# Kernel tuning notes

Measured on AMD Instinct MI355X. Metric: run time of the kernel, lower is better.

Reference implementation:

```python
import jax, jax.numpy as jnp
from jax import lax
import numpy as np

D_MODEL = 1024
BATCH = 4
SEQ = 4096
DEPTH = 1
DEC_BATCH = 32
DEC_SEQ = 32
PAST_LEN = 2048

CHUNK = 64
GDN_HEADS = 4
GDN_DK = 128
GDN_DV = 128
GDN_CONV = 4
ATT_HEADS = 8
ATT_DH = 64
BAND_CHUNKS = 8
WINDOW = BAND_CHUNKS * CHUNK
MAX_REL = 128
D_FF = 2816
FFN_CONV = 3
EPS = 1e-6

GDN_QKV = GDN_HEADS * (2 * GDN_DK + GDN_DV)
GDN_Z = GDN_HEADS * GDN_DV
ATT_W = ATT_HEADS * ATT_DH
MIX_WIDTH = GDN_HEADS * GDN_DV + ATT_W
IN_COLS = GDN_QKV + GDN_Z + 2 * GDN_HEADS + 3 * ATT_W


def rmsnorm(x, w):
    xf = x.astype(jnp.float32)
    y = xf * lax.rsqrt(jnp.mean(xf * xf, axis=-1, keepdims=True) + EPS)
    return (y * w.astype(jnp.float32)).astype(x.dtype)


def l2norm(x):
    xf = x.astype(jnp.float32)
    return xf * lax.rsqrt(jnp.sum(xf * xf, axis=-1, keepdims=True) + EPS)


def causal_dwconv(x, prev, w):
    width = w.shape[0]
    t = x.shape[1]
    xp = jnp.concatenate([prev.astype(x.dtype), x], axis=1)
    out = sum(xp[:, i:i + t] * w[i].astype(x.dtype) for i in range(width))
    return out, xp[:, xp.shape[1] - (width - 1):]


def gated_delta_chunked(q, k, v, g, beta, s0, chunk):
    B, T, H, DK = q.shape
    DV = v.shape[-1]
    N = T // chunk
    f32 = jnp.float32

    def blocks(a):
        a = a.astype(f32).reshape((B, N, chunk) + a.shape[2:])
        return jnp.moveaxis(a, (1, 3), (0, 2))

    q = blocks(q) * (DK ** -0.5)
    k = blocks(k)
    v = blocks(v)
    g = blocks(g)
    beta = blocks(beta)
    G = jnp.cumsum(g, axis=-1)
    incl = jnp.tril(jnp.ones((chunk, chunk), bool))
    strict = jnp.tril(jnp.ones((chunk, chunk), bool), k=-1)
    diff = G[..., :, None] - G[..., None, :]
    gam = jnp.where(incl, jnp.exp(jnp.where(incl, diff, 0.0)), 0.0)
    kb = k * beta[..., None]
    a_mat = jnp.where(strict, jnp.einsum('nbhid,nbhjd->nbhij', kb, k) * gam, 0.0)
    eye = jnp.eye(chunk, dtype=f32)
    rhs = jnp.concatenate([v * beta[..., None], kb * jnp.exp(G)[..., None]], axis=-1)
    sol = lax.linalg.triangular_solve(eye + a_mat, rhs, left_side=True, lower=True, unit_diagonal=True)
    u_blk, w_blk = sol[..., :DV], sol[..., DV:]
    qk = jnp.where(incl, jnp.einsum('nbhid,nbhjd->nbhij', q, k) * gam, 0.0)
    qg = q * jnp.exp(G)[..., None]
    kg = k * jnp.exp(G[..., -1:] - G)[..., None]
    decay_last = jnp.exp(G[..., -1])

    def step(S, xs):
        qg_c, kg_c, u_c, w_c, qk_c, dl = xs
        v_new = u_c - jnp.einsum('bhck,bhkv->bhcv', w_c, S)
        o = jnp.einsum('bhck,bhkv->bhcv', qg_c, S) + jnp.einsum('bhij,bhjv->bhiv', qk_c, v_new)
        S = S * dl[..., None, None] + jnp.einsum('bhck,bhcv->bhkv', kg_c, v_new)
        return S, o

    S, o = lax.scan(step, s0.astype(f32), (qg, kg, u_blk, w_blk, qk, decay_last))
    o = jnp.moveaxis(o, (0, 2), (1, 3)).reshape(B, T, H, DV)
    return o, S


def gated_deltanet(qkv, z, b_raw, a_raw, conv_prev, s0, conv_w, a_log, dt_bias, norm_w, chunk):
    B, T, _ = qkv.shape
    qkv, conv_state = causal_dwconv(qkv, conv_prev, conv_w)
    qkv = jax.nn.silu(qkv)
    q, k, v = jnp.split(qkv, [GDN_HEADS * GDN_DK, 2 * GDN_HEADS * GDN_DK], axis=-1)
    q = l2norm(q.reshape(B, T, GDN_HEADS, GDN_DK))
    k = l2norm(k.reshape(B, T, GDN_HEADS, GDN_DK))
    v = v.reshape(B, T, GDN_HEADS, GDN_DV)
    beta = jax.nn.sigmoid(b_raw.astype(jnp.float32))
    g = -jnp.exp(a_log.astype(jnp.float32)) * jax.nn.softplus(a_raw.astype(jnp.float32) + dt_bias.astype(jnp.float32))
    o, S = gated_delta_chunked(q, k, v, g, beta, s0, chunk)
    o = rmsnorm(o.astype(qkv.dtype), norm_w) * jax.nn.silu(z.reshape(B, T, GDN_HEADS, GDN_DV))
    return o.reshape(B, T, GDN_Z), S.astype(s0.dtype), conv_state


def rel_bias_lookup(table, rel):
    idx = jnp.clip(rel, -MAX_REL, MAX_REL) + MAX_REL
    return table[:, idx].astype(jnp.float32)


def band_attention_prompt(q, k, v, table):
    B, T, H, DH = q.shape
    N = T // CHUNK
    nb = BAND_CHUNKS + 1
    qc = q.reshape(B, N, CHUNK, H, DH)
    pad = jnp.zeros((B, WINDOW, H, DH), k.dtype)
    kc = jnp.concatenate([pad, k], axis=1).reshape(B, N + BAND_CHUNKS, CHUNK, H, DH)
    vc = jnp.concatenate([pad, v], axis=1).reshape(B, N + BAND_CHUNKS, CHUNK, H, DH)
    kband = jnp.concatenate([kc[:, m:m + N] for m in range(nb)], axis=2)
    vband = jnp.concatenate([vc[:, m:m + N] for m in range(nb)], axis=2)
    s = jnp.einsum('bnqhd,bnkhd->bnhqk', qc, kband).astype(jnp.float32) * (DH ** -0.5)
    rel = WINDOW + jnp.arange(CHUNK)[:, None] - jnp.arange(nb * CHUNK)[None, :]
    s = s + rel_bias_lookup(table, rel)[None, None]
    key_pos = (jnp.arange(N)[:, None] - BAND_CHUNKS) * CHUNK + jnp.arange(nb * CHUNK)[None, :]
    s = jnp.where((key_pos >= 0)[None, :, None, None, :], s, -jnp.inf)
    p = jax.nn.softmax(s, axis=-1).astype(v.dtype)
    o = jnp.einsum('bnhqk,bnkhd->bnqhd', p, vband)
    return o.reshape(B, T, H, DH)


def band_attention_sample(q, k_new, v_new, k_cache, v_cache, table):
    T = q.shape[1]
    lc = k_cache.shape[1]
    kk = jnp.concatenate([k_cache.astype(k_new.dtype), k_new], axis=1)
    vv = jnp.concatenate([v_cache.astype(v_new.dtype), v_new], axis=1)
    s = jnp.einsum('bqhd,bkhd->bhqk', q, kk).astype(jnp.float32) * (ATT_DH ** -0.5)
    rel = lc + jnp.arange(T)[:, None] - jnp.arange(lc + T)[None, :]
    s = s + rel_bias_lookup(table, rel)[None]
    p = jax.nn.softmax(s, axis=-1).astype(vv.dtype)
    return jnp.einsum('bhqk,bkhd->bqhd', p, vv)


def hybrid_layer(x, band_cache, s0, qkv_prev, ffn_prev, gdn_chunk, lw):
    (norm_mix_pre, w_in, qkv_conv_w, a_log, dt_bias, gdn_norm_w, rel_bias,
     attn_norm_w, w_out, norm_mix_post, norm_ffn_pre, w_gate_up, ffn_conv_w,
     ffn_conv_b, w_down, norm_ffn_post) = lw
    B, T, _ = x.shape
    u = rmsnorm(x, norm_mix_pre)
    p = u @ w_in
    c0 = GDN_QKV
    c1 = c0 + GDN_Z
    c2 = c1 + GDN_HEADS
    c3 = c2 + GDN_HEADS
    c4 = c3 + ATT_W
    c5 = c4 + ATT_W
    qkv_a, z_a, b_a, a_a, q_b, k_b, v_b = jnp.split(p, [c0, c1, c2, c3, c4, c5], axis=-1)
    o_a, s_new, qkv_state = gated_deltanet(qkv_a, z_a, b_a, a_a, qkv_prev, s0, qkv_conv_w,
                                           a_log, dt_bias, gdn_norm_w, gdn_chunk)
    q_b = q_b.reshape(B, T, ATT_HEADS, ATT_DH)
    k_b = k_b.reshape(B, T, ATT_HEADS, ATT_DH)
    v_b = v_b.reshape(B, T, ATT_HEADS, ATT_DH)
    if band_cache is None:
        o_b = band_attention_prompt(q_b, k_b, v_b, rel_bias)
        keep = min(WINDOW, T)
        k_rows, v_rows = k_b[:, T - keep:], v_b[:, T - keep:]
    else:
        o_b = band_attention_sample(q_b, k_b, v_b, band_cache[0], band_cache[1], rel_bias)
        k_rows, v_rows = k_b, v_b
    o_b = rmsnorm(o_b, attn_norm_w).reshape(B, T, ATT_W)
    mix = jnp.concatenate([o_a, o_b], axis=-1) @ w_out
    x = x + rmsnorm(mix, norm_mix_post)
    u = rmsnorm(x, norm_ffn_pre)
    gate, up = jnp.split(u @ w_gate_up, 2, axis=-1)
    gate, ffn_state = causal_dwconv(gate, ffn_prev, ffn_conv_w)
    h = jax.nn.gelu(gate + ffn_conv_b.astype(gate.dtype), approximate=True) * up
    x = x + rmsnorm(h @ w_down, norm_ffn_post)
    return x, k_rows, v_rows, s_new, qkv_state, ffn_state


def setup_inputs(seed: int = 0) -> dict:
    key = jax.random.key(seed)
    ks = jax.random.split(key, 32)
    f32 = jnp.float32
    lc = min(WINDOW, PAST_LEN)

    def nrm(k, shape, scale):
        return jax.random.normal(k, shape, f32) * scale

    def gain(k, n):
        return 1.0 + 0.01 * jax.random.normal(k, (DEPTH, n), f32)

    dt = jnp.exp(jax.random.uniform(ks[9], (DEPTH, GDN_HEADS), f32, np.log(0.001), np.log(0.1)))
    return {
        'x_prompt': nrm(ks[0], (BATCH, SEQ, D_MODEL), 1.0),
        'x_sample': nrm(ks[1], (DEC_BATCH, DEC_SEQ, D_MODEL), 1.0),
        'cache_band_k': nrm(ks[2], (DEPTH, DEC_BATCH, lc, ATT_HEADS, ATT_DH), 1.0),
        'cache_band_v': nrm(ks[3], (DEPTH, DEC_BATCH, lc, ATT_HEADS, ATT_DH), 1.0),
        'state_delta': nrm(ks[4], (DEPTH, DEC_BATCH, GDN_HEADS, GDN_DK, GDN_DV), 0.1),
        'state_qkv_conv': nrm(ks[5], (DEPTH, DEC_BATCH, GDN_CONV - 1, GDN_QKV), 1.0),
        'state_ffn_conv': nrm(ks[6], (DEPTH, DEC_BATCH, FFN_CONV - 1, D_FF), 1.0),
        'norm_mix_pre': gain(ks[7], D_MODEL),
        'w_in': nrm(ks[8], (DEPTH, D_MODEL, IN_COLS), D_MODEL ** -0.5),
        'qkv_conv_w': nrm(ks[10], (DEPTH, GDN_CONV, GDN_QKV), GDN_CONV ** -0.5),
        'a_log': jnp.log(jax.random.uniform(ks[11], (DEPTH, GDN_HEADS), f32, 1.0, 16.0)),
        'dt_bias': dt + jnp.log(-jnp.expm1(-dt)),
        'gdn_norm_w': gain(ks[12], GDN_DV),
        'rel_bias': nrm(ks[13], (DEPTH, ATT_HEADS, 2 * MAX_REL + 1), 0.1),
        'attn_norm_w': gain(ks[14], ATT_DH),
        'w_out': nrm(ks[15], (DEPTH, MIX_WIDTH, D_MODEL), MIX_WIDTH ** -0.5),
        'norm_mix_post': gain(ks[16], D_MODEL),
        'norm_ffn_pre': gain(ks[17], D_MODEL),
        'w_gate_up': nrm(ks[18], (DEPTH, D_MODEL, 2 * D_FF), D_MODEL ** -0.5),
        'ffn_conv_w': nrm(ks[19], (DEPTH, FFN_CONV, D_FF), FFN_CONV ** -0.5),
        'ffn_conv_b': nrm(ks[20], (DEPTH, D_FF), 0.01),
        'w_down': nrm(ks[21], (DEPTH, D_FF, D_MODEL), D_FF ** -0.5),
        'norm_ffn_post': gain(ks[22], D_MODEL),
    }


def _stack(outs, i):
    return jnp.stack([o[i] for o in outs], axis=0)


def reference(x_prompt, x_sample, cache_band_k, cache_band_v, state_delta, state_qkv_conv,
              state_ffn_conv, norm_mix_pre, w_in, qkv_conv_w, a_log, dt_bias, gdn_norm_w,
              rel_bias, attn_norm_w, w_out, norm_mix_post, norm_ffn_pre, w_gate_up,
              ffn_conv_w, ffn_conv_b, w_down, norm_ffn_post):
    weights = (norm_mix_pre, w_in, qkv_conv_w, a_log, dt_bias, gdn_norm_w, rel_bias,
               attn_norm_w, w_out, norm_mix_post, norm_ffn_pre, w_gate_up, ffn_conv_w,
               ffn_conv_b, w_down, norm_ffn_post)
    xp, xs = x_prompt, x_sample
    bp = xp.shape[0]
    outs_p, outs_s = [], []
    for l in range(DEPTH):
        lw = tuple(w[l] for w in weights)
        s0_p = jnp.zeros((bp, GDN_HEADS, GDN_DK, GDN_DV), xp.dtype)
        qkv0_p = jnp.zeros((bp, GDN_CONV - 1, GDN_QKV), xp.dtype)
        ffn0_p = jnp.zeros((bp, FFN_CONV - 1, D_FF), xp.dtype)
        xp, kp, vp, sp, cqp, cfp = hybrid_layer(xp, None, s0_p, qkv0_p, ffn0_p, CHUNK, lw)
        xs, ksm, vsm, ssm, cqs, cfs = hybrid_layer(
            xs, (cache_band_k[l], cache_band_v[l]), state_delta[l], state_qkv_conv[l],
            state_ffn_conv[l], xs.shape[1], lw)
        outs_p.append((kp, vp, sp, cqp, cfp))
        outs_s.append((ksm, vsm, ssm, cqs, cfs))
# ... rest of the reference not shown
```

## Files before the change

kernel.hip:

```cpp
#include <hip/hip_runtime.h>
#include <cstdio>
#include <cstdint>
namespace pg8 {
#define PG8_LAS __attribute__((address_space(3)))
typedef unsigned short bf16_t;
typedef short bf16x8 __attribute__((ext_vector_type(8)));
typedef float f32x4 __attribute__((ext_vector_type(4)));
typedef unsigned u32x4 __attribute__((ext_vector_type(4)));
constexpr int BM = 256, BK = 64, HALF = 128, HTB = HALF * BK * 2  , STAGE_BYTES = 8 * HTB, NXCD = 8, WGM = 8;

__host__ __device__ __forceinline__ int lds_byte(int r, int c) { const int st = (r >> 4) * 2 + (c >> 5), rr = r & 15, cc = c & 31, ob = rr * 64 + cc * 2; return st * 1024 + (ob ^ (((ob >> 9) & 1) << 5)); }
__host__ __device__ __forceinline__ void stage_rc(int b, int& R, int& C) { const int st = b / 1024, sb = b % 1024, swz = sb ^ (((sb >> 9) & 1) << 5); R = (st >> 1) * 16 + swz / 64; C = (st & 1) * 32 + (swz % 64) / 2; }
__host__ __device__ __forceinline__ int perm32(int rho) { const int n = rho >> 4, i = rho & 15; return 8 * (i >> 2) + 4 * n + (i & 3); }

struct Unit { int pm, pn, kq; };
struct Gemm { const bf16_t* A; const bf16_t* Bt; int M, N, K, ld; };

struct StaticOrder {
    int nM, nN, nwg, G, c;
    __host__ __device__ void init(int M, int N, int G_, int c_) { nM = M / BM; nN = N / BM; nwg = nM * nN; G = G_; c = c_; }
    __host__ __device__ bool next(int i, Unit& u) const {
        const long L = (long)i * G + c; if (L >= nwg) return false;
        int wgid = (int)L; { const int q = nwg / NXCD, r = nwg % NXCD, xcd = wgid % NXCD, off = wgid / NXCD; wgid = (xcd < r ? xcd * (q + 1) : r * (q + 1) + (xcd - r) * q) + off; }
        const int nig = WGM * nN, gid = wgid / nig, fm = gid * WGM, gsz = (nM - fm) < WGM ? (nM - fm) : WGM;
// ... 467 lines not shown
        for (int i = 0; i < 16; ++i) { float a[16];
#pragma unroll
            for (int j4 = 0; j4 < 4; ++j4) if (4 * j4 < i) { const f32x4 t = *(const LAS f32x4*)(tdp + i * 16 + 4 * j4); a[4 * j4] = t.x; a[4 * j4 + 1] = t.y; a[4 * j4 + 2] = t.z; a[4 * j4 + 3] = t.w; }
            float s0 = (i == c) ? 1.f : 0.f, s1 = 0.f;
#pragma unroll
            for (int j = 0; j < i; ++j) { if (j & 1) s1 = fmaf(-a[j], y[j], s1); else s0 = fmaf(-a[j], y[j], s0); }
            y[i] = s0 + s1;
            const int pc = 8 * (c >> 2) + (c & 3);
            TB[(bb * 16 + i) * 32 + pc] = f2bf(y[i]); TB[(bb * 16 + i) * 32 + pc + 4] = 0; }
    }
    __syncthreads();
    {
        const int cl = lane & 15, q = lane >> 4;
        const f32x4 zero4 = {0.f, 0.f, 0.f, 0.f};
        const LAS unsigned char* amn = (const LAS unsigned char*)AMN + cl * 160 + q * 16;
        const LAS unsigned char* tbp = (const LAS unsigned char*)TB + cl * 64 + q * 16;
#pragma unroll 1
        for (int nt = 0; nt < 2; ++nt) {
            const int col = 32 * wave + 16 * nt + cl;
            f32x4 X[4];
#pragma unroll
            for (int b4 = 0; b4 < 4; ++b4) {
                f32x4 R;
#pragma unroll
                for (int r = 0; r < 4; ++r) R[r] = RHS[(16 * b4 + 4 * q + r) * 256 + col];
                if (b4 == 1) R = MFMA16(*(const LAS bf16x8*)(amn + 16 * 160), pack8(X[0], zero4), R);
                if (b4 == 2) R = MFMA16(*(const LAS bf16x8*)(amn + 32 * 160), pack8(X[0], X[1]), R);
                if (b4 == 3) { R = MFMA16(*(const LAS bf16x8*)(amn + 48 * 160), pack8(X[0], X[1]), R); R = MFMA16(*(const LAS bf16x8*)(amn + 48 * 160 + 64), pack8(X[2], zero4), R); }
                X[b4] = MFMA16(*(const LAS bf16x8*)(tbp + b4 * 16 * 64), pack8(R, zero4), zero4);
            }
            if (wave < 4) {
#pragma unroll
                for (int b4 = 0; b4 < 4; ++b4) *(v2u*)(o_ut + col * 64 + 16 * b4 + 4 * q) = (v2u){pk2(X[b4][0], X[b4][1]), pk2(X[b4][2], X[b4][3])};
            } else { const int pk = kperm(col - 128);
#pragma unroll
                for (int b4 = 0; b4 < 4; ++b4)
#pragma unroll
                    for (int r = 0; r < 4; ++r) o_w[(16 * b4 + 4 * q + r) * 128 + pk] = f2bf(X[b4][r]); }
        }
    }
    __syncthreads();
}

constexpr int SB_W = 0, SB_QG = 18432, SB_KGT = 36864, SB_QK = 57344, SB_UT = 67584, SB_SIZE = 76800;
__device__ __forceinline__ bf16x8 ldfrag(const LAS unsigned char* p) { return *(const LAS bf16x8*)p; }
#define SCAN_BAR() asm volatile("s_waitcnt lgkmcnt(0)\n\ts_barrier" ::: "memory")
__device__ __forceinline__ void scan_half(LAS unsigned char* lds, int half, int nsteps, int nrows, const bf16* gmain, size_t main_stride, const bf16* gqk, size_t qk_stride, const float* DLp,
                                          const float* S0, float* Sout, bf16* MX  , unsigned dumpoff  , gu32* prog, int tid, int lane, int wave) {
    if (wave >= 4) {
        const int lt = tid - 256;
        const unsigned v16 = (unsigned)lt * 16u;
        v4u A[16], B[16];
#define LD_LOAD(R, nn) do { const char* mp_ = (const char*)(gmain + (size_t)(nn) * main_stride); \
            _Pragma("unroll") for (int k = 0; k < 12; ++k) R[k] = *(const v4u*)(mp_ + k * 4096 + v16); \
            _Pragma("unroll") for (int k = 0; k < 2; ++k) R[12 + k] = *(const v4u*)((const char*)(gqk + (size_t)(nn) * qk_stride) + k * 4096 + v16); \
            _Pragma("unroll") for (int k = 0; k < 2; ++k) R[14 + k] = *(const v4u*)(mp_ + 49152 + half * 8192 + k * 4096 + v16); } while (0)
#define LD_WRITE(R, buf) do { LAS unsigned char* bb_ = lds + (buf) * SB_SIZE; \
            _Pragma("unroll") for (int k = 0; k < 12; ++k) { const int a_ = k >> 2, within_ = lt + 256 * (k & 3); \
                const int dst_ = (a_ == 0 ? SB_W + (within_ >> 4) * 288 + (within_ & 15) * 16 : a_ == 1 ? SB_QG + (within_ >> 4) * 288 + (within_ & 15) * 16 : SB_KGT + (within_ >> 3) * 160 + (within_ & 7) * 16); \
                *(LAS v4u*)(bb_ + dst_) = R[k]; } \
            _Pragma("unroll") for (int k = 0; k < 2; ++k) { const int within_ = lt + 256 * k; *(LAS v4u*)(bb_ + SB_QK + (within_ >> 3) * 160 + (within_ & 7) * 16) = R[12 + k]; } \
            _Pragma("unroll") for (int k = 0; k < 2; ++k) { const int within_ = lt + 256 * k; *(LAS v4u*)(bb_ + SB_UT + (within_ >> 3) * 144 + (within_ & 7) * 16) = R[14 + k]; } } while (0)
        LD_LOAD(A, 0);
        if (nsteps > 1) LD_LOAD(B, 1);
        LD_WRITE(A, 0);
        asm volatile("" ::: "memory");
        if (nsteps > 2) LD_LOAD(A, 2);
        SCAN_BAR();
#pragma unroll 1
        for (int n = 0; n < nsteps; n += 2) {
            if (n + 1 < nsteps) { LD_WRITE(B, 1); asm volatile("" ::: "memory"); if (n + 3 < nsteps) LD_LOAD(B, n + 3); SCAN_BAR(); }
            if (n + 2 < nsteps) { LD_WRITE(A, 0); asm volatile("" ::: "memory"); if (n + 4 < nsteps) LD_LOAD(A, n + 4); SCAN_BAR(); }
        }
#undef LD_LOAD
#undef LD_WRITE
    } else {
        const int cl = lane & 15, q = lane >> 4, cw = wave, c0 = 64 * half + 16 * cw;
        f32x4 S[8];
#pragma unroll
        for (int mt = 0; mt < 8; ++mt)
#pragma unroll
            for (int r = 0; r < 4; ++r) S[mt][r] = S0 ? S0[(16 * mt + 4 * q + r) * 128 + c0 + cl] : 0.f;
        const unsigned laneoff = (unsigned)q * (4u * D * 2u) + (unsigned)(c0 + cl) * 2u;
        dumpoff += (unsigned)lane * 2u;
        const int dlbits = (int)__float_as_uint(lane < nsteps ? DLp[lane] : 1.f);
#define SCAN_STEP(n, buf) do { \
        SCAN_BAR();                                            \
        if (prog && tid == 0) __hip_atomic_store(prog, (unsigned)(n) + 1u, RLX_AGENT); \
        const LAS unsigned char* bb_ = lds + (buf) * SB_SIZE; \
        const float dl_ = __uint_as_float(__builtin_amdgcn_readlane(dlbits, (n))); \
        bf16x8 Sb_[4]; \
        _Pragma("unroll") for (int ks = 0; ks < 4; ++ks) Sb_[ks] = pack8(S[2 * ks], S[2 * ks + 1]); \
        f32x4 vn_[4], o_[4]; \
        _Pragma("unroll") for (int mt = 0; mt < 4; ++mt) { \
            f32x4 aw_ = {0.f, 0.f, 0.f, 0.f}, ao_ = {0.f, 0.f, 0.f, 0.f}; \
            const LAS unsigned char* wp_ = bb_ + SB_W + (16 * mt + cl) * 288 + q * 16; const LAS unsigned char* qp_ = bb_ + SB_QG + (16 * mt + cl) * 288 + q * 16; \
            _Pragma("unroll") for (int ks = 0; ks < 4; ++ks) { aw_ = MFMA16(ldfrag(wp_ + ks * 64), Sb_[ks], aw_); ao_ = MFMA16(ldfrag(qp_ + ks * 64), Sb_[ks], ao_); } \
            const v2u uu_ = *(const LAS v2u*)(bb_ + SB_UT + (16 * cw + cl) * 144 + (16 * mt + 4 * q) * 2); \
            vn_[mt] = (f32x4){bflo(uu_.x) - aw_[0], bfhi(uu_.x) - aw_[1], bflo(uu_.y) - aw_[2], bfhi(uu_.y) - aw_[3]}; \
            o_[mt] = ao_; } \
        bf16x8 Vb_[2]; \
        _Pragma("unroll") for (int ks = 0; ks < 2; ++ks) Vb_[ks] = pack8(vn_[2 * ks], vn_[2 * ks + 1]); \
        _Pragma("unroll") for (int mt = 0; mt < 4; ++mt) { const LAS unsigned char* kp_ = bb_ + SB_QK + (16 * mt + cl) * 160 + q * 16; \
            _Pragma("unroll") for (int ks = 0; ks < 2; ++ks) o_[mt] = MFMA16(ldfrag(kp_ + ks * 64), Vb_[ks], o_[mt]); } \
        _Pragma("unroll") for (int mt = 0; mt < 8; ++mt) { S[mt] = S[mt] * dl_; const LAS unsigned char* kp_ = bb_ + SB_KGT + (16 * mt + cl) * 160 + q * 16; \
            _Pragma("unroll") for (int ks = 0; ks < 2; ++ks) S[mt] = MFMA16(ldfrag(kp_ + ks * 64), Vb_[ks], S[mt]); } \
        _Pragma("unroll") for (int mt = 0; mt < 4; ++mt) _Pragma("unroll") for (int r = 0; r < 4; ++r) { const int row_ = 16 * mt + 4 * q + r; \
            const unsigned off_ = (row_ < nrows) ? (unsigned)(n) * (64u * D * 2u) + (unsigned)(16 * mt + r) * (D * 2u) + laneoff : dumpoff; \
            *(bf16*)((char*)MX + off_) = f2bf(o_[mt][r]); } \
    } while (0)
#pragma unroll 1
        for (int n = 0; n < nsteps; n += 2) {
            SCAN_STEP(n, 0);
            if (n + 1 < nsteps) SCAN_STEP(n + 1, 1);
        }
#undef SCAN_STEP
#pragma unroll
        for (int mt = 0; mt < 8; ++mt)
#pragma unroll
            for (int r = 0; r < 4; ++r) Sout[(16 * mt + 4 * q + r) * 128 + c0 + cl] = S[mt][r];
    }
    __syncthreads();
}
#undef SCAN_BAR

__device__ __forceinline__ void scan_helper(gu32* prog, const bf16* gmain, size_t main_stride, const bf16* gqk, size_t qk_stride, float* sink, int tid, int lane) {
    constexpr int AHEAD = 6;
    unsigned acc = 0u;
    const unsigned vmain = (unsigned)tid * 128u, vqk = (unsigned)(tid & 63) * 128u;
#pragma unroll 1
    for (int n = 0; n < 64; ++n) {
        if (n > AHEAD) {
            if (lane == 0) { unsigned sp = 0u; while ((int)__hip_atomic_load(prog, RLX_AGENT) < n - AHEAD && ++sp < 200000u) __builtin_amdgcn_s_sleep(16); }
        }
        const unsigned a = *(const unsigned*)((const char*)(gmain + (size_t)n * main_stride) + vmain);
        const unsigned c = *(const unsigned*)((const char*)(gqk + (size_t)n * qk_stride) + vqk);
        acc ^= a ^ c;
    }
    if (acc == 0x9e3779b9u) *sink = 0.f;
}

__device__ __forceinline__ void phase_gdn_finish(const bf16* P, bf16* MIXIN, const float* gnw, int gw, int NGW, int lane) {
    const f32x2 gw2 = *(const f32x2*)(gnw + 2 * lane);
    for (int it = gw; it < M * 4; it += NGW) {
        const int m = it >> 2, h = it & 3;
        unsigned* op = (unsigned*)(MIXIN + (size_t)m * D + h * 128) + lane;
        const unsigned ow = *op, zw = *((const unsigned*)(P + (size_t)m * NIN + PC_Z + h * 128) + lane);
        const float o0 = bflo(ow), o1 = bfhi(ow), z0 = bflo(zw), z1 = bfhi(zw);
        const float rstd = rsq_(wave_sum(o0 * o0 + o1 * o1) * (1.f / 128.f) + EPS);
        *op = pk2(o0 * rstd * gw2.x * z0 * sigmoidf_(z0), o1 * rstd * gw2.y * z1 * sigmoidf_(z1));
    }
}

constexpr int ATT_WAVE_LDS = 17920;
constexpr float LOG2E = 1.4426950408889634f;
typedef short v4i16_t __attribute__((ext_vector_type(4)));
__device__ __forceinline__ s16x4 vtr(const LAS unsigned char* p) { return __builtin_bit_cast(s16x4, __builtin_amdgcn_ds_read_tr16_b64_v4i16((LAS v4i16_t*)p)); }
__device__ __forceinline__ void attn_item(LAS unsigned char* wl, int it, const bf16* P, const float* ck, const float* cv, const float* relb, const float* anw, bf16* MIXIN, int lane) {
    LAS unsigned char* KL = wl; LAS unsigned char* VL = wl + 8192; LAS float* SC = (LAS float*)(wl + 16384); LAS float* BT = (LAS float*)(wl + 16640);
    const int r32 = lane & 31, hi = lane >> 5;
    const bool sample = it < 256;
    int b, h, n = 0, half = 0, mq, t0, t1;
    if (sample) { b = it >> 3; h = it & 7; mq = MP + b * 32; t0 = 0; t1 = 9; }
    else { const int idx = it - 256; half = idx & 1; n = (idx >> 1) & 63; h = (idx >> 7) & 7; b = idx >> 10; mq = b * SEQ + n * 64 + half * 32; t0 = n > 8 ? n - 8 : 0; t1 = n + 1; }
    for (int k = lane; k < 257; k += 64) BT[k] = relb[h * 257 + k] * LOG2E;
    bf16x8 qr[4];
#pragma unroll
    for (int d0 = 0; d0 < 4; ++d0) qr[d0] = *(const bf16x8*)(P + (size_t)(mq + r32) * NIN + PC_QB + h * 64 + d0 * 16 + hi * 8);
    float mrun = -1e30f, lrun = 0.f; f32x16 o0, o1;
#pragma unroll
    for (int r = 0; r < 16; ++r) { o0[r] = 0.f; o1[r] = 0.f; }
    const int ti = lane & 15, blk = (lane >> 4) & 1;
    const LAS unsigned char* vbase = VL + (4 * hi + (ti >> 2)) * 128 + (blk * 16 + 4 * (ti & 3)) * 2;
#pragma unroll 1
    for (int t = t0; t < t1; ++t) {
        int relbase; bool maskhalf = false;
        if (sample && t < 8) {
            relbase = 512 - 64 * t;
#pragma unroll
            for (int i8 = 0; i8 < 8; ++i8) { const int idx = i8 * 64 + lane, key = idx >> 3, c8 = idx & 7; const size_t off = (((size_t)b * 512 + 64 * t + key) * 8 + h) * 64 + c8 * 8;
                const f32x4 ka = *(const f32x4*)(ck + off), kb = *(const f32x4*)(ck + off + 4), va = *(const f32x4*)(cv + off), vb = *(const f32x4*)(cv + off + 4);
                *(LAS v4u*)(KL + (c8 * 64 + key) * 16) = (v4u){pk2(ka.x, ka.y), pk2(ka.z, ka.w), pk2(kb.x, kb.y), pk2(kb.z, kb.w)};
                *(LAS v4u*)(VL + key * 128 + c8 * 16) = (v4u){pk2(va.x, va.y), pk2(va.z, va.w), pk2(vb.x, vb.y), pk2(vb.z, vb.w)}; }
        } else {
            size_t rowbase; int nvalid;
            if (sample) { relbase = 0; maskhalf = true; rowbase = (size_t)MP + b * 32; nvalid = 32; }
            else { relbase = 64 * (n - t) + 32 * half; rowbase = (size_t)b * SEQ + t * 64; nvalid = 64; }
#pragma unroll
            for (int i8 = 0; i8 < 8; ++i8) { const int idx = i8 * 64 + lane, key = idx >> 3, c8 = idx & 7; v4u kv = {0u, 0u, 0u, 0u}, vv = {0u, 0u, 0u, 0u};
                if (key < nvalid) { const bf16* rp = P + (rowbase + key) * NIN + h * 64 + c8 * 8; kv = *(const v4u*)(rp + PC_KB); vv = *(const v4u*)(rp + PC_VB); }
                *(LAS v4u*)(KL + (c8 * 64 + key) * 16) = kv; *(LAS v4u*)(VL + key * 128 + c8 * 16) = vv; }
        }
        f32x16 p0, p1;
#pragma unroll
        for (int r = 0; r < 16; ++r) { p0[r] = 0.f; p1[r] = 0.f; }
#pragma unroll
        for (int d0 = 0; d0 < 4; ++d0) { const bf16x8 k0 = *(const LAS bf16x8*)(KL + (2 * d0 + hi) * 1024 + r32 * 16), k1 = *(const LAS bf16x8*)(KL + (2 * d0 + hi) * 1024 + 512 + r32 * 16);
            p0 = MFMA32(k0, qr[d0], p0); p1 = MFMA32(k1, qr[d0], p1); }
        const float SC2 = 0.125f * LOG2E;
        if (relbase - 63 >= 128) { const float bc = BT[256];
#pragma unroll
            for (int r = 0; r < 16; ++r) { p0[r] = p0[r] * SC2 + bc; p1[r] = p1[r] * SC2 + bc; } }
        else {
#pragma unroll
            for (int r = 0; r < 16; ++r) { const int rel = relbase + r32 - crow(r, hi); int i0 = (rel > 128 ? 128 : rel) + 128, i1 = (rel - 32 > 128 ? 128 : rel - 32) + 128; i0 = i0 < 0 ? 0 : i0; i1 = i1 < 0 ? 0 : i1;
                p0[r] = p0[r] * SC2 + BT[i0]; p1[r] = p1[r] * SC2 + BT[i1]; } }
        if (maskhalf) {
#pragma unroll
            for (int r = 0; r < 16; ++r) p1[r] = -INFINITY; }
        float mx = fmaxf(p0[0], p1[0]);
#pragma unroll
        for (int r = 1; r < 16; ++r) mx = fmaxf(mx, fmaxf(p0[r], p1[r]));
        mx = fmaxf(mx, __shfl_xor(mx, 32));
        const float mnew = fmaxf(mrun, mx); const float alpha = __builtin_amdgcn_exp2f(mrun - mnew); mrun = mnew;
        float sum = 0.f;
#pragma unroll
        for (int r = 0; r < 16; ++r) { p0[r] = __builtin_amdgcn_exp2f(p0[r] - mnew); p1[r] = __builtin_amdgcn_exp2f(p1[r] - mnew); sum += p0[r] + p1[r]; }
        lrun = lrun * alpha + sum;
        if (hi == 0) SC[r32] = alpha;
#pragma unroll
        for (int r = 0; r < 16; ++r) { const float a = SC[crow(r, hi)]; o0[r] *= a; o1[r] *= a; }
#pragma unroll
        for (int s = 0; s < 4; ++s) {
            v4u pw;
            if (s < 2) pw = (v4u){pk2(p0[8 * s + 0], p0[8 * s + 1]), pk2(p0[8 * s + 2], p0[8 * s + 3]), pk2(p0[8 * s + 4], p0[8 * s + 5]), pk2(p0[8 * s + 6], p0[8 * s + 7])};
            else { const int ss = s - 2; pw = (v4u){pk2(p1[8 * ss + 0], p1[8 * ss + 1]), pk2(p1[8 * ss + 2], p1[8 * ss + 3]), pk2(p1[8 * ss + 4], p1[8 * ss + 5]), pk2(p1[8 * ss + 6], p1[8 * ss + 7])}; }
            const bf16x8 pa = __builtin_bit_cast(bf16x8, pw);
            const LAS unsigned char* vp = vbase + (16 * s) * 128;
            const s16x4 a0 = vtr(vp), a1 = vtr(vp + 8 * 128), b0 = vtr(vp + 64), b1 = vtr(vp + 8 * 128 + 64);
            const bf16x8 v0 = {a0[0], a0[1], a0[2], a0[3], a1[0], a1[1], a1[2], a1[3]}, v1 = {b0[0], b0[1], b0[2], b0[3], b1[0], b1[1], b1[2], b1[3]};
            o0 = MFMA32(pa, v0, o0); o1 = MFMA32(pa, v1, o1);
        }
    }
    lrun += __shfl_xor(lrun, 32);
    if (hi == 0) SC[32 + r32] = 1.f / lrun;
    LAS float* OL = (LAS float*)wl;
#pragma unroll
    for (int r = 0; r < 16; ++r) { const int qq = crow(r, hi); const float inv = SC[32 + qq]; OL[qq * 66 + r32] = o0[r] * inv; OL[qq * 66 + 32 + r32] = o1[r] * inv; }
    {
        const int qq = lane >> 1, dh = (lane & 1) * 32; float vals[32]; float ss = 0.f;
#pragma unroll
        for (int k = 0; k < 32; ++k) { vals[k] = OL[qq * 66 + dh + k]; ss += vals[k] * vals[k]; }
        ss += __shfl_xor(ss, 1);
        const float rstd = rsq_(ss * (1.f / 64.f) + EPS);
        bf16* op = MIXIN + (size_t)(mq + qq) * D + 512 + h * 64 + dh;
#pragma unroll
        for (int k4 = 0; k4 < 4; ++k4) { v4u o;
            const f32x4 wa = *(const f32x4*)(anw + dh + 8 * k4), wb = *(const f32x4*)(anw + dh + 8 * k4 + 4);
            o.x = pk2(vals[8 * k4 + 0] * rstd * wa.x, vals[8 * k4 + 1] * rstd * wa.y); o.y = pk2(vals[8 * k4 + 2] * rstd * wa.z, vals[8 * k4 + 3] * rstd * wa.w);
            o.z = pk2(vals[8 * k4 + 4] * rstd * wb.x, vals[8 * k4 + 5] * rstd * wb.y); o.w = pk2(vals[8 * k4 + 6] * rstd * wb.z, vals[8 * k4 + 7] * rstd * wb.w);
            *(v4u*)(op + 8 * k4) = o; }
    }
}

__device__ __forceinline__ void load_gemm_row(f32x4 (&v)[4], const bf16* Yb, const float* slab, int ns, int m, int lane) {
    if (m < MP) {
#pragma unroll
        for (int j = 0; j < 4; ++j) { const v2u t = ((const v2u*)(Yb + (size_t)m * D))[lane + 64 * j]; v[j] = (f32x4){bflo(t.x), bfhi(t.x), bflo(t.y), bfhi(t.y)}; }
    } else {
#pragma unroll
        for (int j = 0; j < 4; ++j) v[j] = (f32x4){0.f, 0.f, 0.f, 0.f};
        for (int k = 0; k < ns; ++k) {
#pragma unroll
            for (int j = 0; j < 4; ++j) v[j] += ((const f32x4*)(slab + ((size_t)k * MS + (m - MP)) * D))[lane + 64 * j]; }
    }
}
__device__ __forceinline__ void phase_rows1(const float* xp, const float* xs, const bf16* mixb, const float* slab, int ns, const float* w_post, const float* w_pre2, float* out, bf16* U, int gw, int NGW, int lane) {
    for (int m = gw; m < M; m += NGW) {
        const float* xrow = m < MP ? xp + (size_t)m * D : xs + (size_t)(m - MP) * D;
        f32x4 v[4], xv[4]; float s = 0.f;
        load_gemm_row(v, mixb, slab, ns, m, lane);
#pragma unroll
        for (int j = 0; j < 4; ++j) { xv[j] = ((const f32x4*)xrow)[lane + 64 * j]; s += (v[j].x * v[j].x + v[j].y * v[j].y) + (v[j].z * v[j].z + v[j].w * v[j].w); }
        const float rstd = rsq_(wave_sum(s) * (1.f / D) + EPS); float s2 = 0.f;
#pragma unroll
        for (int j = 0; j < 4; ++j) { const f32x4 g = ((const f32x4*)w_post)[lane + 64 * j]; v[j] = xv[j] + v[j] * rstd * g; ((f32x4*)(out + (size_t)m * D))[lane + 64 * j] = v[j];
            s2 += (v[j].x * v[j].x + v[j].y * v[j].y) + (v[j].z * v[j].z + v[j].w * v[j].w); }
        const float rstd2 = rsq_(wave_sum(s2) * (1.f / D) + EPS);
        unsigned long long* o8 = (unsigned long long*)(U + (size_t)m * D) + lane;
#pragma unroll
        for (int j = 0; j < 4; ++j) { const f32x4 g = ((const f32x4*)w_pre2)[lane + 64 * j]; const f32x4 t = v[j] * rstd2 * g;
            o8[64 * j] = (unsigned long long)pk2(t.x, t.y) | ((unsigned long long)pk2(t.z, t.w) << 32); }
    }
}
__device__ __forceinline__ void phase_rows2(const bf16* dnb, const float* slab, int ns, const float* w, float* out, int gw, int NGW, int lane) {
    for (int m = gw; m < M; m += NGW) {
        f32x4 v[4]; float s = 0.f;
        load_gemm_row(v, dnb, slab, ns, m, lane);
#pragma unroll
        for (int j = 0; j < 4; ++j) s += (v[j].x * v[j].x + v[j].y * v[j].y) + (v[j].z * v[j].z + v[j].w * v[j].w);
        const float rstd = rsq_(wave_sum(s) * (1.f / D) + EPS);
#pragma unroll
        for (int j = 0; j < 4; ++j) { const f32x4 g = ((const f32x4*)w)[lane + 64 * j]; f32x4* op = (f32x4*)(out + (size_t)m * D) + lane + 64 * j; *op = *op + v[j] * rstd * g; }
    }
}
__device__ __forceinline__ float gelu_tanh(float x) { const float y = 0.7978845608028654f * (x + 0.044715f * x * x * x); const float t = 1.f - 2.f * __builtin_amdgcn_rcpf(1.f + __builtin_amdgcn_exp2f(2.8853900817779268f * y)); return 0.5f * x * (1.f + t); }
__device__ __forceinline__ void unpack8(const v4u t, float (&g)[8]) { g[0] = bflo(t.x); g[1] = bfhi(t.x); g[2] = bflo(t.y); g[3] = bfhi(t.y); g[4] = bflo(t.z); g[5] = bfhi(t.z); g[6] = bflo(t.w); g[7] = bfhi(t.w); }
__device__ __forceinline__ void phase_h(const bf16* Gt, bf16* UP, const float* st_ffn, const float* cw, const float* cb, float* out, int gtid, int nth) {
    constexpr int CG = FF / 8, RB = 16, NRB = M / RB;
    for (int task = gtid; task < NRB * CG; task += nth) {
        const int rb = task / CG, c = (task % CG) * 8; const int m0 = rb * RB;
        const bool smp = m0 >= MP; const int tl = smp ? 32 : SEQ;
        int tpos = smp ? ((m0 - MP) & 31) : (m0 & (SEQ - 1)); const int bsm = smp ? ((m0 - MP) >> 5) : (m0 >> 12);
        float w0[8], w1[8], w2[8], bb[8];
        { const f32x4 a = *(const f32x4*)(cw + c), b2 = *(const f32x4*)(cw + c + 4); w0[0] = a.x; w0[1] = a.y; w0[2] = a.z; w0[3] = a.w; w0[4] = b2.x; w0[5] = b2.y; w0[6] = b2.z; w0[7] = b2.w; }
        { const f32x4 a = *(const f32x4*)(cw + FF + c), b2 = *(const f32x4*)(cw + FF + c + 4); w1[0] = a.x; w1[1] = a.y; w1[2] = a.z; w1[3] = a.w; w1[4] = b2.x; w1[5] = b2.y; w1[6] = b2.z; w1[7] = b2.w; }
        { const f32x4 a = *(const f32x4*)(cw + 2 * FF + c), b2 = *(const f32x4*)(cw + 2 * FF + c + 4); w2[0] = a.x; w2[1] = a.y; w2[2] = a.z; w2[3] = a.w; w2[4] = b2.x; w2[5] = b2.y; w2[6] = b2.z; w2[7] = b2.w; }
        { const f32x4 a = *(const f32x4*)(cb + c), b2 = *(const f32x4*)(cb + c + 4); bb[0] = a.x; bb[1] = a.y; bb[2] = a.z; bb[3] = a.w; bb[4] = b2.x; bb[5] = b2.y; bb[6] = b2.z; bb[7] = b2.w; }
        float g0[8], g1[8];
        if (tpos >= 2) { unpack8(*(const v4u*)(Gt + (size_t)(m0 - 2) * FF + c), g0); unpack8(*(const v4u*)(Gt + (size_t)(m0 - 1) * FF + c), g1); }
        else if (smp) {
#pragma unroll
            for (int e = 0; e < 8; ++e) { g0[e] = st_ffn[((size_t)bsm * 2 + 0) * FF + c + e]; g1[e] = st_ffn[((size_t)bsm * 2 + 1) * FF + c + e]; } }
        else {
#pragma unroll
            for (int e = 0; e < 8; ++e) { g0[e] = 0.f; g1[e] = 0.f; } }
#pragma unroll 4
        for (int i = 0; i < RB; ++i) {
            const int m = m0 + i;
            float g2[8], up[8], hv[8];
            unpack8(*(const v4u*)(Gt + (size_t)m * FF + c), g2); unpack8(*(const v4u*)(UP + (size_t)m * FF + c), up);
#pragma unroll
            for (int e = 0; e < 8; ++e) { const float x = w0[e] * g0[e] + w1[e] * g1[e] + w2[e] * g2[e] + bb[e]; hv[e] = gelu_tanh(x) * up[e]; }
            *(v4u*)(UP + (size_t)m * FF + c) = (v4u){pk2(hv[0], hv[1]), pk2(hv[2], hv[3]), pk2(hv[4], hv[5]), pk2(hv[6], hv[7])};
            if (tpos + i >= tl - 2) { const int k = tpos + i - (tl - 2); float* op = (smp ? out + O_FCS : out + O_FCP) + ((size_t)bsm * 2 + k) * FF + c;
#pragma unroll
                for (int e = 0; e < 8; ++e) op[e] = g2[e]; }
#pragma unroll
            for (int e = 0; e < 8; ++e) { g0[e] = g1[e]; g1[e] = g2[e]; }
        }
    }
}

#ifndef MK_N_LAUNCHES
#define MK_N_LAUNCHES 1
#endif
constexpr int NPH = 11;
constexpr int N_LAUNCHES = MK_N_LAUNCHES;
struct Args { const float* in[23]; float* out; unsigned char* ws; int ph_lo, ph_hi, li, pad; };
__global__ void __launch_bounds__(NWAVES * 64, 2) hybrid_fwd(Args args) {
    extern __shared__ __attribute__((aligned(16))) unsigned char lds_raw[];
    LAS unsigned char* lds = (LAS unsigned char*)lds_raw;
    volatile LAS unsigned* MISC = (volatile LAS unsigned*)(lds + MISC_OFF);
    const int tid = threadIdx.x, lane = tid & 63, wave = __builtin_amdgcn_readfirstlane(tid >> 6);
    const int G = gridDim.x; const int bx = blockIdx.x; const int vcu = (G % 8 == 0) ? (bx % 8) * (G / 8) + bx / 8 : bx;
    unsigned char* ws = args.ws; float* out = args.out;
    gu32* ctl = (gu32*)(ws + WS_CTL);
#define x_prompt (args.in[0])
#define x_sample (args.in[1])
#define cache_k (args.in[2])
#define cache_v (args.in[3])
#define state_delta (args.in[4])
#define state_qkv (args.in[5])
#define state_ffn (args.in[6])
#define norm_mix_pre (args.in[7])
#define w_in (args.in[8])
#define qkv_conv_w (args.in[9])
#define a_log (args.in[10])
#define dt_bias (args.in[11])
#define gdn_norm_w (args.in[12])
#define rel_bias (args.in[13])
#define attn_norm_w (args.in[14])
#define w_out (args.in[15])
#define norm_mix_post (args.in[16])
#define norm_ffn_pre (args.in[17])
#define w_gate_up (args.in[18])
#define ffn_conv_w (args.in[19])
#define ffn_conv_b (args.in[20])
#define w_down (args.in[21])
#define norm_ffn_post (args.in[22])
#define Win_t ((bf16*)(ws + WS_WIN))
#define Wout_t ((bf16*)(ws + WS_WOUT))
#define Wgu_t ((bf16*)(ws + WS_WGU))
#define Wdn_t ((bf16*)(ws + WS_WDN))
#define AB ((float*)(ws + WS_AB))
#define DL ((float*)(ws + WS_DL))
#define U ((bf16*)(ws + WS_U))
#define GQK ((bf16*)(ws + WS_GQK))
#define GS ((bf16*)(ws + WS_GS))
#define P ((bf16*)(ws + WS_P))
#define MIXIN ((bf16*)(ws + WS_MIXIN))
#define MIXB ((bf16*)(ws + WS_P))
#define SLAB1 ((float*)(ws + WS_P + 34 * MiB))
#define DOWNB ((bf16*)(ws + WS_U))
#define SLAB2 ((float*)(ws + WS_G))
#define Gt ((bf16*)(ws + WS_G))
#define UP ((bf16*)(ws + WS_UP))
#define GMAIN ((bf16*)out)

    for (int u = tid; u < 64; u += NWAVES * 64) ((LAS unsigned*)(lds + MISC_OFF))[u] = 0u;
    __syncthreads();
    XcdBarrier bar; bar.bar = (unsigned*)(ctl + CW_BAR); bar.x = 0; bar.st = nullptr;
    if (N_LAUNCHES == 1) bar = xcd_barrier_post((unsigned*)(ctl + CW_BAR), MISC + 8);
#define GRID_BAR() do { if (N_LAUNCHES == 1) xcd_barrier(bar); } while (0)
    const int lo = args.ph_lo, hi_ = args.ph_hi;
#define IN(k) (lo <= (k) && (k) < hi_)
#define BOTH(k) (IN(k) && IN((k) + 1))
    const int gw = vcu * NWAVES + wave, NGW = G * NWAVES, gtid = bx * (NWAVES * 64) + tid, nth = G * NWAVES * 64;

    if (IN(0)) { phase_prologue(lds, x_prompt, x_sample, norm_mix_pre, w_in, w_out, w_gate_up, w_down, ws, vcu, G, tid, lane, wave); if (BOTH(0)) GRID_BAR(); }

    if (IN(1)) {
        pg8::Gemm g{U, Win_t, M, NIN, D, D}; pg8::StaticOrder S; S.init(M, NIN, G, bx);
        pg8::EpiBf16<0> E{P, NIN, nullptr, 0, 0, 1.f};
        pg8::gemm_phase<pg8::EpiBf16<0>, pg8::StaticOrder, true, true>(lds, g, S, E);
        if (BOTH(1)) GRID_BAR();
    }

    if (IN(2)) {
        phase_copy_outputs(P, out, gtid, nth);
        for (int u = bx; u < 1152; u += G) gdn_pre_unit(lds, u, P, AB, state_qkv, qkv_conv_w, a_log, dt_bias, GMAIN, GQK, GS, DL, tid, lane, wave);
        if (BOTH(2)) GRID_BAR();
    }

    if (IN(3)) {
        if (bx < 32) {
            const int sidx = bx & 15, half = bx >> 4; const int b = sidx >> 2, h = sidx & 3; const int u0 = b * 256 + h * 64; const size_t m0 = (size_t)b * SEQ;
            scan_half(lds, half, 64, 64, GMAIN + (size_t)u0 * 32768, 32768, GQK + (size_t)u0 * 4096, 4096, DL + u0, nullptr, out + O_DP + (size_t)(b * 4 + h) * 16384,
                      MIXIN + m0 * D + h * 128, (unsigned)(((size_t)M * D - (m0 * D + h * 128)) * 2), half == 0 ? ctl + 1024 + 64 * sidx : (gu32*)nullptr, tid, lane, wave);
        } else if (bx >= G - 16) {
            const int sidx = bx - (G - 16); const int b = sidx >> 2, h = sidx & 3; const int u0 = b * 256 + h * 64;
            scan_helper(ctl + 1024 + 64 * sidx, GMAIN + (size_t)u0 * 32768, 32768, GQK + (size_t)u0 * 4096, 4096, (float*)(ws + WS_DL + 65536), tid, lane);
        } else {
            for (int hu = bx - 32; hu < 256; hu += (G - 48)) {
                const int su = hu >> 1, half = hu & 1; const int b = su >> 2, h = su & 3; const size_t m0 = (size_t)MP + b * 32; const bf16* base = GS + (size_t)su * 36864;
                scan_half(lds, half, 1, 32, base, 0, base + 32768, 0, DL + 1024 + su, state_delta + (size_t)su * 16384, out + O_DS + (size_t)su * 16384,
                          MIXIN + m0 * D + h * 128, (unsigned)(((size_t)M * D - (m0 * D + h * 128)) * 2), (gu32*)nullptr, tid, lane, wave);
            }
            LAS unsigned char* wl = lds + wave * ATT_WAVE_LDS;
            for (int it = (bx - 32) * NWAVES + wave; it < 4352; it += (G - 48) * NWAVES) attn_item(wl, it, P, cache_k, cache_v, rel_bias, attn_norm_w, MIXIN, lane);
        }
        if (BOTH(3)) GRID_BAR();
    }

    if (IN(4)) { phase_gdn_finish(P, MIXIN, gdn_norm_w, gw, NGW, lane); if (BOTH(4)) GRID_BAR(); }

    if (IN(5)) {
        { pg8::Gemm g{MIXIN, Wout_t, MP, D, D, D}; pg8::StaticOrder S; S.init(MP, D, G, bx);
          pg8::EpiBf16<0> E{MIXB, D, nullptr, 0, 0, 1.f};
          pg8::gemm_phase<pg8::EpiBf16<0>, pg8::StaticOrder, true, true>(lds, g, S, E); }
        { pg8::Gemm g{MIXIN, Wout_t, M, D, 256, D}; pg8::SplitOrder S; S.init(MP / 256, MS / 256, D / 256, 4, bx);
          pg8::EpiF32 E{SLAB1 - (size_t)MP * D, D, (size_t)MS * D};
          pg8::gemm_phase<pg8::EpiF32, pg8::SplitOrder, true, true>(lds, g, S, E); }
        if (BOTH(5)) GRID_BAR();
    }

    if (IN(6)) { phase_rows1(x_prompt, x_sample, MIXB, SLAB1, 4, norm_mix_post, norm_ffn_pre, out, U, gw, NGW, lane); if (BOTH(6)) GRID_BAR(); }

    if (IN(7)) {
        pg8::Gemm g{U, Wgu_t, M, 2 * FF, D, D}; pg8::StaticOrder S; S.init(M, 2 * FF, G, bx);
        pg8::EpiBf16<0> E{Gt, FF, nullptr, FF, (size_t)M * FF, 1.f};
        pg8::gemm_phase<pg8::EpiBf16<0>, pg8::StaticOrder, true, true>(lds, g, S, E);
        if (BOTH(7)) GRID_BAR();
    }

    if (IN(8)) { phase_h(Gt, UP, state_ffn, ffn_conv_w, ffn_conv_b, out, gtid, nth); if (BOTH(8)) GRID_BAR(); }

    if (IN(9)) {
        { pg8::Gemm g{UP, Wdn_t, MP, D, FF, FF}; pg8::StaticOrder S; S.init(MP, D, G, bx);
          pg8::EpiBf16<0> E{DOWNB, D, nullptr, 0, 0, 1.f};
          pg8::gemm_phase<pg8::EpiBf16<0>, pg8::StaticOrder, true, true>(lds, g, S, E); }
        { pg8::Gemm g{UP, Wdn_t, M, D, 256, FF}; pg8::SplitOrder S; S.init(MP / 256, MS / 256, D / 256, 11, bx);
          pg8::EpiF32 E{SLAB2 - (size_t)MP * D, D, (size_t)MS * D};
          pg8::gemm_phase<pg8::EpiF32, pg8::SplitOrder, true, true>(lds, g, S, E); }
        if (BOTH(9)) GRID_BAR();
    }

    if (IN(10)) phase_rows2(DOWNB, SLAB2, 11, norm_ffn_post, out, gw, NGW, lane);
#undef IN
#undef BOTH
#undef GRID_BAR
}

extern "C" void kernel_launch(void* const* d_in, const int* in_sizes, int n_in, void* d_out, int out_size, void* d_ws, size_t ws_size, hipStream_t stream) {
    static int grid = 0;
    if (grid == 0) {
        if (n_in != 23 || out_size != 23699456 || ws_size < WS_END) { fprintf(stderr, "kernel_launch: unexpected shapes (n_in %d, out %d, ws %zu); nothing launched\n", n_in, out_size, ws_size); grid = -1; return; }
        int dev = 0, cus = 0, per_cu = 0;
        if (hipGetDevice(&dev) != hipSuccess || hipDeviceGetAttribute(&cus, hipDeviceAttributeMultiprocessorCount, dev) != hipSuccess) { grid = -1; return; }
        if (hipFuncSetAttribute((const void*)hybrid_fwd, hipFuncAttributeMaxDynamicSharedMemorySize, LDS_BYTES) != hipSuccess) { fprintf(stderr, "kernel_launch: hipFuncSetAttribute failed\n"); grid = -1; return; }
        if (hipOccupancyMaxActiveBlocksPerMultiprocessor(&per_cu, (const void*)hybrid_fwd, NWAVES * 64, LDS_BYTES) != hipSuccess || per_cu < 1) fprintf(stderr, "kernel_launch: occupancy query reports %d\n", per_cu);
        (void)hipGetLastError();
        grid = cus;
    }
    if (grid < 0) return;
    if (hipMemsetAsync((char*)d_ws + WS_CTL, 0, CTL_ZERO_BYTES, stream) != hipSuccess) { fprintf(stderr, "kernel_launch: memset failed\n"); return; }
    Args a{};
    for (int i = 0; i < 23; ++i) a.in[i] = (const float*)d_in[i];
    a.out = (float*)d_out; a.ws = (unsigned char*)d_ws;
    if (N_LAUNCHES == 1) { a.ph_lo = 0; a.ph_hi = NPH; a.li = 0; hipLaunchKernelGGL(hybrid_fwd, dim3(grid), dim3(NWAVES * 64), LDS_BYTES, stream, a); }
    else for (int li = 0; li < NPH; ++li) { a.ph_lo = li; a.ph_hi = li + 1; a.li = li; hipLaunchKernelGGL(hybrid_fwd, dim3(grid), dim3(NWAVES * 64), LDS_BYTES, stream, a);
#ifdef PROBE_DUP
        if (li == PROBE_DUP) hipLaunchKernelGGL(hybrid_fwd, dim3(grid), dim3(NWAVES * 64), LDS_BYTES, stream, a);
#endif
    }
    const hipError_t le = hipPeekAtLastError();
    if (le != hipSuccess) fprintf(stderr, "kernel_launch: launch failed: %s\n", hipGetErrorName(le));
}
```

Baseline: 1.019 ms.

## Prefetch next K/V band tile into registers, pad K LDS layout, cache bias table

Changes the chunk-band attention inner loop so the global loads of the next key/value chunk go into registers while the current chunk is computed, instead of loading and storing each tile at the top of the iteration. The K tile in LDS moves to a row-major layout padded to 144 bytes per row to avoid bank conflicts on the MFMA operand reads. The per-head relative-bias table is reloaded only when the head changes between work items. These cost extra registers (16 v4u) and more LDS per wave, which can lower occupancy.

```diff
diff --git a/kernel.hip b/kernel.hip
--- a/kernel.hip
+++ b/kernel.hip
@@ -643,18 +643,18 @@
     }
 }
 
-constexpr int ATT_WAVE_LDS = 17920;
+constexpr int ATT_WAVE_LDS = 18944;
 constexpr float LOG2E = 1.4426950408889634f;
 typedef short v4i16_t __attribute__((ext_vector_type(4)));
 __device__ __forceinline__ s16x4 vtr(const LAS unsigned char* p) { return __builtin_bit_cast(s16x4, __builtin_amdgcn_ds_read_tr16_b64_v4i16((LAS v4i16_t*)p)); }
-__device__ __forceinline__ void attn_item(LAS unsigned char* wl, int it, const bf16* P, const float* ck, const float* cv, const float* relb, const float* anw, bf16* MIXIN, int lane) {
-    LAS unsigned char* KL = wl; LAS unsigned char* VL = wl + 8192; LAS float* SC = (LAS float*)(wl + 16384); LAS float* BT = (LAS float*)(wl + 16640);
+__device__ __forceinline__ void attn_item(LAS unsigned char* wl, int it, int& bt_h, const bf16* P, const float* ck, const float* cv, const float* relb, const float* anw, bf16* MIXIN, int lane) {
+    LAS unsigned char* KL = wl; LAS unsigned char* VL = wl + 9216; LAS float* SC = (LAS float*)(wl + 17408); LAS float* BT = (LAS float*)(wl + 17664);
     const int r32 = lane & 31, hi = lane >> 5;
     const bool sample = it < 256;
     int b, h, n = 0, half = 0, mq, t0, t1;
     if (sample) { b = it >> 3; h = it & 7; mq = MP + b * 32; t0 = 0; t1 = 9; }
     else { const int idx = it - 256; half = idx & 1; n = (idx >> 1) & 63; h = (idx >> 7) & 7; b = idx >> 10; mq = b * SEQ + n * 64 + half * 32; t0 = n > 8 ? n - 8 : 0; t1 = n + 1; }
-    for (int k = lane; k < 257; k += 64) BT[k] = relb[h * 257 + k] * LOG2E;
+    if (h != bt_h) { for (int k = lane; k < 257; k += 64) BT[k] = relb[h * 257 + k] * LOG2E; bt_h = h; }
     bf16x8 qr[4];
 #pragma unroll
     for (int d0 = 0; d0 < 4; ++d0) qr[d0] = *(const bf16x8*)(P + (size_t)(mq + r32) * NIN + PC_QB + h * 64 + d0 * 16 + hi * 8);
@@ -663,30 +663,38 @@
     for (int r = 0; r < 16; ++r) { o0[r] = 0.f; o1[r] = 0.f; }
     const int ti = lane & 15, blk = (lane >> 4) & 1;
     const LAS unsigned char* vbase = VL + (4 * hi + (ti >> 2)) * 128 + (blk * 16 + 4 * (ti & 3)) * 2;
+    v4u kvr[8], vvr[8];
+#define ATT_LOADT(tt) do { const char* tb_ = (const char*)(P + (sample ? (size_t)MP + b * 32 : (size_t)b * SEQ + (size_t)(tt) * 64) * NIN + h * 64); \
+        _Pragma("unroll") for (int i8 = 0; i8 < 8; ++i8) { kvr[i8] = *(const v4u*)(tb_ + i8 * (8 * NIN * 2) + PC_KB * 2 + loff); vvr[i8] = *(const v4u*)(tb_ + i8 * (8 * NIN * 2) + PC_VB * 2 + loff); \
+            if (sample && i8 >= 4) { kvr[i8] = (v4u){0u, 0u, 0u, 0u}; vvr[i8] = (v4u){0u, 0u, 0u, 0u}; } } } while (0)
+    const unsigned loff = (unsigned)(lane >> 3) * (unsigned)(NIN * 2) + (unsigned)(lane & 7) * 16u;
+    if (!sample) ATT_LOADT(t0);
 #pragma unroll 1
     for (int t = t0; t < t1; ++t) {
         int relbase; bool maskhalf = false;
         if (sample && t < 8) {
             relbase = 512 - 64 * t;
-#pragma unroll
-            for (int i8 = 0; i8 < 8; ++i8) { const int idx = i8 * 64 + lane, key = idx >> 3, c8 = idx & 7; const size_t off = (((size_t)b * 512 + 64 * t + key) * 8 + h) * 64 + c8 * 8;
+            int lq_ = lane; asm volatile("" : "+v"(lq_));
+#pragma unroll
+            for (int i8 = 0; i8 < 8; ++i8) { const int idx = i8 * 64 + lq_, key = idx >> 3, c8 = idx & 7; const size_t off = (((size_t)b * 512 + 64 * t + key) * 8 + h) * 64 + c8 * 8;
                 const f32x4 ka = *(const f32x4*)(ck + off), kb = *(const f32x4*)(ck + off + 4), va = *(const f32x4*)(cv + off), vb = *(const f32x4*)(cv + off + 4);
-                *(LAS v4u*)(KL + (c8 * 64 + key) * 16) = (v4u){pk2(ka.x, ka.y), pk2(ka.z, ka.w), pk2(kb.x, kb.y), pk2(kb.z, kb.w)};
+                *(LAS v4u*)(KL + key * 144 + c8 * 16) = (v4u){pk2(ka.x, ka.y), pk2(ka.z, ka.w), pk2(kb.x, kb.y), pk2(kb.z, kb.w)};
                 *(LAS v4u*)(VL + key * 128 + c8 * 16) = (v4u){pk2(va.x, va.y), pk2(va.z, va.w), pk2(vb.x, vb.y), pk2(vb.z, vb.w)}; }
         } else {
-            size_t rowbase; int nvalid;
-            if (sample) { relbase = 0; maskhalf = true; rowbase = (size_t)MP + b * 32; nvalid = 32; }
-            else { relbase = 64 * (n - t) + 32 * half; rowbase = (size_t)b * SEQ + t * 64; nvalid = 64; }
-#pragma unroll
-            for (int i8 = 0; i8 < 8; ++i8) { const int idx = i8 * 64 + lane, key = idx >> 3, c8 = idx & 7; v4u kv = {0u, 0u, 0u, 0u}, vv = {0u, 0u, 0u, 0u};
-                if (key < nvalid) { const bf16* rp = P + (rowbase + key) * NIN + h * 64 + c8 * 8; kv = *(const v4u*)(rp + PC_KB); vv = *(const v4u*)(rp + PC_VB); }
-                *(LAS v4u*)(KL + (c8 * 64 + key) * 16) = kv; *(LAS v4u*)(VL + key * 128 + c8 * 16) = vv; }
+            if (sample) { relbase = 0; maskhalf = true; ATT_LOADT(t); }
+            else relbase = 64 * (n - t) + 32 * half;
+            int ln_ = lane; asm volatile("" : "+v"(ln_));
+            LAS unsigned char* kw_ = KL + (ln_ >> 3) * 144 + (ln_ & 7) * 16; LAS unsigned char* vw_ = VL + (ln_ >> 3) * 128 + (ln_ & 7) * 16;
+#pragma unroll
+            for (int i8 = 0; i8 < 8; ++i8) { *(LAS v4u*)(kw_ + i8 * 1152) = kvr[i8]; *(LAS v4u*)(vw_ + i8 * 1024) = vvr[i8]; }
+            asm volatile("" ::: "memory");
+            if (!sample && t + 1 < t1) ATT_LOADT(t + 1);
         }
         f32x16 p0, p1;
 #pragma unroll
         for (int r = 0; r < 16; ++r) { p0[r] = 0.f; p1[r] = 0.f; }
 #pragma unroll
-        for (int d0 = 0; d0 < 4; ++d0) { const bf16x8 k0 = *(const LAS bf16x8*)(KL + (2 * d0 + hi) * 1024 + r32 * 16), k1 = *(const LAS bf16x8*)(KL + (2 * d0 + hi) * 1024 + 512 + r32 * 16);
+        for (int d0 = 0; d0 < 4; ++d0) { const bf16x8 k0 = *(const LAS bf16x8*)(KL + r32 * 144 + (2 * d0 + hi) * 16), k1 = *(const LAS bf16x8*)(KL + (32 + r32) * 144 + (2 * d0 + hi) * 16);
             p0 = MFMA32(k0, qr[d0], p0); p1 = MFMA32(k1, qr[d0], p1); }
         const float SC2 = 0.125f * LOG2E;
         if (relbase - 63 >= 128) { const float bc = BT[256];
@@ -723,6 +731,7 @@
             o0 = MFMA32(pa, v0, o0); o1 = MFMA32(pa, v1, o1);
         }
     }
+#undef ATT_LOADT
     lrun += __shfl_xor(lrun, 32);
     if (hi == 0) SC[32 + r32] = 1.f / lrun;
     LAS float* OL = (LAS float*)wl;
@@ -919,7 +928,8 @@
                           MIXIN + m0 * D + h * 128, (unsigned)(((size_t)M * D - (m0 * D + h * 128)) * 2), (gu32*)nullptr, tid, lane, wave);
             }
             LAS unsigned char* wl = lds + wave * ATT_WAVE_LDS;
-            for (int it = (bx - 32) * NWAVES + wave; it < 4352; it += (G - 48) * NWAVES) attn_item(wl, it, P, cache_k, cache_v, rel_bias, attn_norm_w, MIXIN, lane);
+            int bt_h = -1;
+            for (int it = (bx - 32) * NWAVES + wave; it < 4352; it += (G - 48) * NWAVES) attn_item(wl, it, bt_h, P, cache_k, cache_v, rel_bias, attn_norm_w, MIXIN, lane);
         }
         if (BOTH(3)) GRID_BAR();
     }
```

Measured after the change: 965.9 us. 1.06x faster.
